# Kernel tuning notes

Measured on AMD Instinct MI355X. Metric: run time of the kernel, lower is better.

## Reference

```python
import math
import jax, jax.numpy as jnp
from jax import lax


D_MODEL = 1024
BATCH = 2
SEQ = 8192
DEPTH = 2
DEC_BATCH = 128
DEC_SEQ = 8
PAST_LEN = 8192

N_A_LAYERS = DEPTH // 2
N_B_LAYERS = DEPTH - N_A_LAYERS
GLA_HEADS = 4
GLA_DK = D_MODEL // 2 // GLA_HEADS
GLA_DV = D_MODEL // GLA_HEADS
GLA_RANK = 16
GLA_TAU = 16.0
GLA_CHUNK = 64
IN_A_COLS = 2 * GLA_HEADS * GLA_DK + 2 * GLA_HEADS * GLA_DV + GLA_RANK
SWA_HEADS = 16
SWA_KV_HEADS = 4
SWA_GROUP = SWA_HEADS // SWA_KV_HEADS
SWA_HEAD_DIM = 64
WINDOW = 128
REL_BUCKETS = 32
REL_MAX_DIST = 128
D_FF = 4 * D_MODEL
PLE_DIM = 256
EPS = 1e-6


def rmsnorm(x, gain):
    xf = x.astype(jnp.float32)
    xf = xf * lax.rsqrt(jnp.mean(xf * xf, axis=-1, keepdims=True) + EPS)
    return (xf * gain.astype(jnp.float32)).astype(x.dtype)


def rel_bucket(d):
    max_exact = REL_BUCKETS // 2
    df = jnp.maximum(d, 1).astype(jnp.float32)
    large = max_exact + (jnp.log(df / max_exact) / math.log(REL_MAX_DIST / max_exact)
                         * (REL_BUCKETS - max_exact)).astype(jnp.int32)
    large = jnp.minimum(large, REL_BUCKETS - 1)
    return jnp.where(d < max_exact, d, large)


def gla_recurrence(q, k, v, lg, s0):
    b, s = q.shape[:2]
    c = GLA_CHUNK if s % GLA_CHUNK == 0 else s
    nc = s // c

    def to_chunks(t):
        return t.reshape(b, nc, c, GLA_HEADS, t.shape[-1]).transpose(1, 0, 3, 2, 4)

    causal = jnp.tril(jnp.ones((c, c), bool))[:, :, None]

    def step(state, inp):
        qc, kc, vc, lc = [t.astype(jnp.float32) for t in inp]
        bc = jnp.cumsum(lc, axis=-2)
        diff = bc[:, :, :, None, :] - bc[:, :, None, :, :]
        decay = jnp.where(causal, jnp.exp(jnp.where(causal, diff, 0.0)), 0.0)
        attn = jnp.einsum('bhid,bhjd,bhijd->bhij', qc, kc, decay)
        o = jnp.einsum('bhij,bhje->bhie', attn, vc) + jnp.einsum('bhid,bhde->bhie', qc * jnp.exp(bc), state)
        last = bc[:, :, -1:, :]
        new_state = (jnp.exp(last[:, :, 0, :])[..., None] * state
                     + jnp.einsum('bhjd,bhje->bhde', kc * jnp.exp(last - bc), vc))
        return new_state, o

    s_fin, o = lax.scan(step, s0.astype(jnp.float32),
                        (to_chunks(q), to_chunks(k), to_chunks(v), to_chunks(lg)))
    o = o.transpose(1, 0, 3, 2, 4).reshape(b, s, GLA_HEADS, GLA_DV)
    return o, s_fin


def gla_mixer(hn, s0, w_in, w_a2, b_a2, o_gain, w_out):
    b, s, _ = hn.shape
    nq = GLA_HEADS * GLA_DK
    nv = GLA_HEADS * GLA_DV
    proj = hn @ w_in
    q, k, v, g, a = jnp.split(proj, [nq, 2 * nq, 2 * nq + nv, 2 * nq + 2 * nv], axis=-1)
    lg = jax.nn.log_sigmoid((a @ w_a2 + b_a2).astype(jnp.float32)) / GLA_TAU
    o, s_fin = gla_recurrence(q.reshape(b, s, GLA_HEADS, GLA_DK) * GLA_DK ** -0.5,
                              k.reshape(b, s, GLA_HEADS, GLA_DK),
                              v.reshape(b, s, GLA_HEADS, GLA_DV),
                              lg.reshape(b, s, GLA_HEADS, GLA_DK), s0)
    o = rmsnorm(o.astype(hn.dtype), o_gain).reshape(b, s, nv)
    return (o * jax.nn.silu(g)) @ w_out, s_fin.astype(hn.dtype)


def swa_core(q, k, v, qpos, kpos, rel_bias, sinks):
    n, nq = qpos.shape
    nk = kpos.shape[1]
    d = qpos[:, :, None] - kpos[:, None, :]
    valid = (d >= 0) & (d < WINDOW) & (kpos[:, None, :] >= 0)
    bias = rel_bias.astype(jnp.float32).T[:, rel_bucket(jnp.maximum(d, 0))]
    bias = bias.reshape(SWA_KV_HEADS, SWA_GROUP, n, nq, nk).transpose(2, 0, 1, 3, 4)
    logits = jnp.einsum('bnqhgd,bnshd->bnhgqs', q, k).astype(jnp.float32) * SWA_HEAD_DIM ** -0.5 + bias
    logits = jnp.where(valid[None, :, None, None], logits, -jnp.inf)
    sink = sinks.astype(jnp.float32).reshape(SWA_KV_HEADS, SWA_GROUP)[:, :, None, None]
    m = jnp.maximum(jnp.max(logits, axis=-1, keepdims=True), sink)
    e = jnp.exp(logits - m)
    p = e / (jnp.sum(e, axis=-1, keepdims=True) + jnp.exp(sink - m))
    return jnp.einsum('bnhgqs,bnshd->bnqhgd', p.astype(v.dtype), v)


def swa_mixer(hn, k_new, v_new, past_k, past_v, w_q, w_o, sinks, rel_bias):
    b, s, _ = hn.shape
    q = (hn @ w_q).reshape(b, s, SWA_KV_HEADS, SWA_GROUP, SWA_HEAD_DIM)
    if past_k is None:
        nb = s // WINDOW
        q = q.reshape(b, nb, WINDOW, SWA_KV_HEADS, SWA_GROUP, SWA_HEAD_DIM)

        def band(t):
            tb = jnp.concatenate([jnp.zeros_like(t[:, :WINDOW]), t], axis=1)
            tb = tb.reshape(b, nb + 1, WINDOW, SWA_KV_HEADS, SWA_HEAD_DIM)
            return jnp.concatenate([tb[:, :-1], tb[:, 1:]], axis=2)

        kb, vb = band(k_new), band(v_new)
        qpos = jnp.arange(s, dtype=jnp.int32).reshape(nb, WINDOW)
        kpos = ((jnp.arange(nb, dtype=jnp.int32)[:, None] - 1) * WINDOW
                + jnp.arange(2 * WINDOW, dtype=jnp.int32)[None, :])
    else:
        n_past = past_k.shape[1]
        kb = jnp.concatenate([past_k, k_new], axis=1)[:, None]
        vb = jnp.concatenate([past_v, v_new], axis=1)[:, None]
        q = q[:, None]
        qpos = (PAST_LEN + jnp.arange(s, dtype=jnp.int32))[None]
        kpos = (PAST_LEN - n_past + jnp.arange(n_past + s, dtype=jnp.int32))[None]
    o = swa_core(q, kb, vb, qpos, kpos, rel_bias, sinks)
    return o.reshape(b, s, SWA_HEADS * SWA_HEAD_DIM) @ w_o


def sq_relu_mlp(hn, w_up, w_down):
    return jnp.square(jax.nn.relu(hn @ w_up)) @ w_down


def trunk(x, p, gla_state, past_k, past_v, w):
    h = x
    b, s, _ = x.shape
    gla_states = []
    k_sh = v_sh = None
    for i in range(DEPTH):
        hn = rmsnorm(h, w['norm_mix'][i])
        if i < N_A_LAYERS:
            y, s_fin = gla_mixer(hn, gla_state[i], w['w_in_a'][i], w['w_a2'][i], w['b_a2'][i],
                                 w['gla_o_gain'][i], w['w_out_a'][i])
            gla_states.append(s_fin)
        else:
            j = i - N_A_LAYERS
            y = swa_mixer(hn, k_sh, v_sh, past_k, past_v, w['w_q_b'][j], w['w_o_b'][j],
                          w['sinks'][j], w['rel_bias'])
        h = h + y
        h = h + sq_relu_mlp(rmsnorm(h, w['norm_mlp'][i]), w['w_up'][i], w['w_down'][i])
        gate = jax.nn.sigmoid(rmsnorm(h, w['norm_ple'][i]) @ w['w_ple_gate'][i])
        h = h + gate * (p[i] @ w['w_ple'][i])
        if i == N_A_LAYERS - 1:
            kv = rmsnorm(h, w['norm_kv']) @ w['w_kv']
            k_sh, v_sh = jnp.split(kv, 2, axis=-1)
            k_sh = k_sh.reshape(b, s, SWA_KV_HEADS, SWA_HEAD_DIM)
            v_sh = v_sh.reshape(b, s, SWA_KV_HEADS, SWA_HEAD_DIM)
    y = rmsnorm(h, w['norm_final'])
    if past_k is None:
        keep = min(WINDOW, s)
        new_k, new_v = k_sh[:, s - keep:], v_sh[:, s - keep:]
    else:
        n_past = past_k.shape[1]
        new_k = jnp.concatenate([past_k, k_sh], axis=1)[:, -n_past:]
        new_v = jnp.concatenate([past_v, v_sh], axis=1)[:, -n_past:]
    return y, jnp.stack(gla_states), new_k, new_v


def setup_inputs(seed: int = 0) -> dict:
    key = jax.random.key(seed)
    ks = iter(jax.random.split(key, 32))

    def nrm(shape, scale):
        return jax.random.normal(next(ks), shape, jnp.float32) * scale

    def gain(shape):
        return 1.0 + nrm(shape, 0.02)

    n_win = min(WINDOW, PAST_LEN)
    return {
        'x_prompt': nrm((BATCH, SEQ, D_MODEL), 1.0),
        'x_sample': nrm((DEC_BATCH, DEC_SEQ, D_MODEL), 1.0),
        'state_gla': nrm((N_A_LAYERS, DEC_BATCH, GLA_HEADS, GLA_DK, GLA_DV), 0.5),
        'cache_win_k': nrm((DEC_BATCH, n_win, SWA_KV_HEADS, SWA_HEAD_DIM), 1.0),
        'cache_win_v': nrm((DEC_BATCH, n_win, SWA_KV_HEADS, SWA_HEAD_DIM), 1.0),
        'p_prompt': nrm((DEPTH, BATCH, SEQ, PLE_DIM), 1.0),
        'p_sample': nrm((DEPTH, DEC_BATCH, DEC_SEQ, PLE_DIM), 1.0),
        'norm_mix': gain((DEPTH, D_MODEL)),
        'norm_mlp': gain((DEPTH, D_MODEL)),
        'norm_ple': gain((DEPTH, D_MODEL)),
        'norm_kv': gain((D_MODEL,)),
        'norm_final': gain((D_MODEL,)),
        'w_in_a': nrm((N_A_LAYERS, D_MODEL, IN_A_COLS), D_MODEL ** -0.5),
        'w_a2': nrm((N_A_LAYERS, GLA_RANK, GLA_HEADS * GLA_DK), GLA_RANK ** -0.5),
        'b_a2': nrm((N_A_LAYERS, GLA_HEADS * GLA_DK), 0.1),
        'gla_o_gain': gain((N_A_LAYERS, GLA_DV)),
        'w_out_a': nrm((N_A_LAYERS, GLA_HEADS * GLA_DV, D_MODEL), (GLA_HEADS * GLA_DV) ** -0.5),
        'w_kv': nrm((D_MODEL, 2 * SWA_KV_HEADS * SWA_HEAD_DIM), D_MODEL ** -0.5),
        'w_q_b': nrm((N_B_LAYERS, D_MODEL, SWA_HEADS * SWA_HEAD_DIM), D_MODEL ** -0.5),
        'w_o_b': nrm((N_B_LAYERS, SWA_HEADS * SWA_HEAD_DIM, D_MODEL), (SWA_HEADS * SWA_HEAD_DIM) ** -0.5),
        'sinks': nrm((N_B_LAYERS, SWA_HEADS), 0.5),
        'rel_bias': nrm((REL_BUCKETS, SWA_HEADS), 0.5),
        'w_up': nrm((DEPTH, D_MODEL, D_FF), D_MODEL ** -0.5),
        'w_down': nrm((DEPTH, D_FF, D_MODEL), D_FF ** -0.5),
        'w_ple': nrm((DEPTH, PLE_DIM, D_MODEL), PLE_DIM ** -0.5),
        'w_ple_gate': nrm((DEPTH, D_MODEL, D_MODEL), D_MODEL ** -0.5),
    }


def reference(x_prompt, x_sample, state_gla, cache_win_k, cache_win_v, p_prompt, p_sample,
              norm_mix, norm_mlp, norm_ple, norm_kv, norm_final,
              w_in_a, w_a2, b_a2, gla_o_gain, w_out_a,
              w_kv, w_q_b, w_o_b, sinks, rel_bias,
              w_up, w_down, w_ple, w_ple_gate):
    w = dict(norm_mix=norm_mix, norm_mlp=norm_mlp, norm_ple=norm_ple, norm_kv=norm_kv,
             norm_final=norm_final, w_in_a=w_in_a, w_a2=w_a2, b_a2=b_a2, gla_o_gain=gla_o_gain,
             w_out_a=w_out_a, w_kv=w_kv, w_q_b=w_q_b, w_o_b=w_o_b, sinks=sinks, rel_bias=rel_bias,
             w_up=w_up, w_down=w_down, w_ple=w_ple, w_ple_gate=w_ple_gate)
    b = x_prompt.shape[0]
    gla0_prompt = jnp.zeros((N_A_LAYERS, b, GLA_HEADS, GLA_DK, GLA_DV), x_prompt.dtype)
    y_prompt, state_gla_prompt, cache_win_k_prompt, cache_win_v_prompt = trunk(
        x_prompt, p_prompt, gla0_prompt, None, None, w)
    y_sample, state_gla_sample, cache_win_k_sample, cache_win_v_sample = trunk(
        x_sample, p_sample, state_gla, cache_win_k, cache_win_v, w)
    return (y_prompt, y_sample, state_gla_prompt, state_gla_sample,
            cache_win_k_prompt, cache_win_v_prompt, cache_win_k_sample, cache_win_v_sample)
```

## Files before the change

### kernel.hip

```cpp
#include <hip/hip_runtime.h>
#include <hip/hip_cooperative_groups.h>
#include <cstdio>
#include <cstdint>
namespace cg = cooperative_groups;

#define LAS __attribute__((address_space(3)))
#define GAS __attribute__((address_space(1)))
typedef unsigned short bf16_t;
typedef short bf16x8 __attribute__((ext_vector_type(8)));
typedef short s16x4 __attribute__((ext_vector_type(4)));
typedef float f32x4 __attribute__((ext_vector_type(4)));
typedef float f32x2 __attribute__((ext_vector_type(2)));
typedef unsigned u32x4 __attribute__((ext_vector_type(4)));
typedef unsigned u32x2 __attribute__((ext_vector_type(2)));

#ifndef MK_SPLIT
#define MK_SPLIT 0
#endif

constexpr int DM = 1024, SEQ = 8192, NBATCH = 2, MP = NBATCH * SEQ, SB = 128, SS = 8, MS = SB * SS, M = MP + MS, NPAN = M / 256;
constexpr int NQK = 512, NV = 1024, N_IN = 3584, FF = 4096, PLE = 256, NKVQ = 1536, IN_A_COLS = 3088;
constexpr int NCHUNK = 128, NBH = 8, NCH_ALL = NBH * NCHUNK;
constexpr float EPS = 1e-6f, LOG2E = 1.4426950408889634f;
constexpr int HID_SPLIT = 51;
// ... 554 lines not shown
        if (!OUT) {
#pragma unroll
            for (int dt = 0; dt < 8; ++dt)
#pragma unroll
                for (int t = 0; t < 2; ++t) { u32x2 w; w.x = pk2(S[dt][t][0], S[dt][t][1]); w.y = pk2(S[dt][t][2], S[dt][t][3]);
                    *(u32x2*)(US + ((size_t)item * 256 + 16 * (2 * wave + t) + l15) * 128 + 16 * dt + 4 * g) = w; }
            if (tid < 128) DVS[(size_t)item * 128 + tid] = fexp(lsum);
        }
    }
}
template <int NSTEP>
__device__ __forceinline__ void gla_scan(bf16_t* UT, const float* DV, float* state_out, int gtid, int gthreads) {
    for (int idx = gtid; idx < NBH * 256 * 64; idx += gthreads) {
        const int bh = idx >> 14, rem = idx & 16383, e = rem >> 6, dp = rem & 63;
        unsigned* base = (unsigned*)UT + (size_t)bh * NSTEP * 16384 + e * 64 + dp;
        const float* dv = DV + (size_t)bh * NSTEP * 128 + 2 * dp;
        float s0 = 0.f, s1 = 0.f;
        for (int c0 = 0; c0 < NSTEP; c0 += 32) {
            unsigned uu[32]; f32x2 dd[32];
#pragma unroll
            for (int k = 0; k < 32; ++k) { uu[k] = base[(size_t)(c0 + k) * 16384]; dd[k] = *(const f32x2*)(dv + (size_t)(c0 + k) * 128); }
#pragma unroll
            for (int k = 0; k < 32; ++k) { base[(size_t)(c0 + k) * 16384] = pk2(s0, s1); s0 = dd[k].x * s0 + bflo(uu[k]); s1 = dd[k].y * s1 + bfhi(uu[k]); }
        }
        (void)state_out;
    }
}
__device__ __forceinline__ void gla_sample_pair(LAS unsigned char* lds, int base_item, const bf16_t* Q1, const bf16_t* K1, const bf16_t* V1, const bf16_t* G1, const bf16_t* LGp,
                                                const float* S0in, float* Sout, const float* ogain, bf16_t* OG, int tid) {
    const int hb = tid >> 8, t = tid & 255, item = base_item + hb, sb = item >> 2, h = item & 3; const size_t r0 = (size_t)MP + sb * 8;
    LAS float* qaT = (LAS float*)(lds + hb * 16384);
    LAS float* qsT = qaT + 1024, *kdT = qsT + 1024, *dvs = kdT + 1024, *att = dvs + 128, *red = att + 64;
    if (t < 128) { const int d = t; float bcv[8], s = 0.f;
#pragma unroll
        for (int i = 0; i < 8; ++i) { s += bf2f(LGp[(r0 + i) * NQK + h * 128 + d]); bcv[i] = s; }
#pragma unroll
        for (int i = 0; i < 8; ++i) { const float qv = bf2f(Q1[(r0 + i) * NQK + h * 128 + d]), kv = bf2f(K1[(r0 + i) * NQK + h * 128 + d]);
            qaT[d * 8 + i] = qv * fexp(bcv[i] - bcv[7]); qsT[d * 8 + i] = qv * fexp(bcv[i]); kdT[d * 8 + i] = kv * fexp(bcv[7] - bcv[i]); }
        dvs[d] = fexp(bcv[7]); }
    __syncthreads();
    if (t < 64) { const int i = t >> 3, j = t & 7; float s = 0.f;
        for (int d = 0; d < 128; ++d) s += qaT[d * 8 + i] * kdT[d * 8 + j];
        att[t] = (j <= i) ? s : 0.f; }
    __syncthreads();
    const int e = t; float v[8], o[8];
#pragma unroll
    for (int j = 0; j < 8; ++j) { v[j] = bf2f(V1[(r0 + j) * NV + h * 256 + e]); o[j] = 0.f; }
    const float* S0 = S0in + ((size_t)item * 128) * 256 + e; float* SO = Sout + ((size_t)item * 128) * 256 + e;
    for (int d0 = 0; d0 < 128; d0 += 32) { float sv[32];
#pragma unroll
        for (int k = 0; k < 32; ++k) sv[k] = __builtin_nontemporal_load(S0 + (size_t)(d0 + k) * 256);
#pragma unroll
        for (int k = 0; k < 32; ++k) { const int d = d0 + k; const f32x4 qa = *(LAS f32x4*)(qsT + d * 8), qb = *(LAS f32x4*)(qsT + d * 8 + 4), ka = *(LAS f32x4*)(kdT + d * 8), kb = *(LAS f32x4*)(kdT + d * 8 + 4);
            o[0] += qa.x * sv[k]; o[1] += qa.y * sv[k]; o[2] += qa.z * sv[k]; o[3] += qa.w * sv[k]; o[4] += qb.x * sv[k]; o[5] += qb.y * sv[k]; o[6] += qb.z * sv[k]; o[7] += qb.w * sv[k];
            __builtin_nontemporal_store(dvs[d] * sv[k] + ((ka.x * v[0] + ka.y * v[1]) + (ka.z * v[2] + ka.w * v[3])) + ((kb.x * v[4] + kb.y * v[5]) + (kb.z * v[6] + kb.w * v[7])), SO + (size_t)d * 256); }
    }
#pragma unroll
    for (int i = 0; i < 8; ++i)
#pragma unroll
        for (int j = 0; j <= i; ++j) o[i] += att[i * 8 + j] * v[j];
    const int wv = t >> 6;
#pragma unroll
    for (int i = 0; i < 8; ++i) { const float s = wave_sum(o[i] * o[i]); if ((t & 63) == 0) red[i * 4 + wv] = s; }
    __syncthreads();
    const float gn = ogain[e];
#pragma unroll
    for (int i = 0; i < 8; ++i) { const f32x4 rr = *(LAS f32x4*)(red + i * 4); const float rms = frsq(((rr.x + rr.y) + (rr.z + rr.w)) * (1.f / 256.f) + EPS);
        const size_t off = (r0 + i) * NV + h * 256 + e; const float gv = bf2f(G1[off]);
        OG[off] = (bf16_t)(pk2(o[i] * rms * gn * gv * fsigmoid(gv), 0.f) & 0xffffu); }
    __syncthreads();
}

constexpr int VT_LD = 72;
struct AttnP { const bf16_t* KV; const bf16_t* Qb; bf16_t* AO; const float* pk; const float* pv; float* ock; float* ocv; const float* sinks; const float* relb; };
constexpr int ATT_BUF = 32768 + 256 * VT_LD * 2 + 2048;
struct AttnRegs { u32x4 a[12]; };
#define ATT_DECODE(item) const bool smp = (item) >= 512; int b, kh, qblk, sb = 0; \
    if (!smp) { b = (item) >> 8; kh = ((item) >> 6) & 3; qblk = (item) & 63; } else { const int it_ = (item) - 512; sb = it_ >> 2; kh = it_ & 3; b = 0; qblk = 1; } \
    const long s0 = (long)b * SEQ + (long)qblk * 128; (void)s0; (void)sb
__device__ __forceinline__ void attn_load(int item, const AttnP& P, AttnRegs& R, int tid) {
    ATT_DECODE(item);
    if (!smp) {
#pragma unroll
        for (int j = 0; j < 4; ++j) { const int i = tid + NTHREADS * j, row = i >> 3, ch = i & 7; u32x4 wk = {0u, 0u, 0u, 0u}, wv = {0u, 0u, 0u, 0u};
            if (qblk > 0 || row >= 128) { const bf16_t* src = P.KV + (size_t)(s0 - 128 + row) * 512 + kh * 64 + ch * 8; wk = *(const u32x4*)src; wv = *(const u32x4*)(src + 256); }
            R.a[j] = wk; R.a[4 + j] = wv; }
    } else {
#pragma unroll
        for (int j = 0; j < 3; ++j) { const int i = tid + NTHREADS * j, row = i >> 3, ch = i & 7;
            u32x4 z = {0u, 0u, 0u, 0u}; R.a[4 * j] = z; R.a[4 * j + 1] = z; R.a[4 * j + 2] = z; R.a[4 * j + 3] = z;
            if (row < 128) { const size_t so = ((size_t)(sb * 128 + row) * 4 + kh) * 64 + ch * 8;
                R.a[4 * j] = *(const u32x4*)(P.pk + so); R.a[4 * j + 1] = *(const u32x4*)(P.pk + so + 4); R.a[4 * j + 2] = *(const u32x4*)(P.pv + so); R.a[4 * j + 3] = *(const u32x4*)(P.pv + so + 4); }
            else if (row < 136) { const bf16_t* src = P.KV + (size_t)(MP + sb * 8 + row - 128) * 512 + kh * 64 + ch * 8; R.a[4 * j] = *(const u32x4*)src; R.a[4 * j + 1] = *(const u32x4*)(src + 256); } }
    }
}
__device__ __forceinline__ void attn_stage(LAS unsigned char* lds, int item, const AttnP& P, const AttnRegs& R, int tid) {
    LAS unsigned char* Kt = lds; LAS bf16_t* Vt = (LAS bf16_t*)(lds + 32768); LAS float* bias2 = (LAS float*)(lds + 32768 + 256 * VT_LD * 2);
    ATT_DECODE(item);
    if (!smp) {
#pragma unroll
        for (int j = 0; j < 4; ++j) { const int i = tid + NTHREADS * j, row = i >> 3, ch = i & 7;
            *(LAS u32x4*)(Kt + row * 128 + ((ch ^ (row & 7)) << 4)) = R.a[j]; *(LAS u32x4*)(Vt + row * VT_LD + ch * 8) = R.a[4 + j]; }
    } else {
#pragma unroll
        for (int j = 0; j < 3; ++j) { const int i = tid + NTHREADS * j, row = i >> 3, ch = i & 7;
            if (i < 144 * 8) { u32x4 wk = R.a[4 * j], wv = R.a[4 * j + 1];
                if (row < 128) { const f32x4 k0 = __builtin_bit_cast(f32x4, R.a[4 * j]), k1 = __builtin_bit_cast(f32x4, R.a[4 * j + 1]), v0 = __builtin_bit_cast(f32x4, R.a[4 * j + 2]), v1 = __builtin_bit_cast(f32x4, R.a[4 * j + 3]);
                    wk = pg8::pack8(k0, k1); wv = pg8::pack8(v0, v1);
                    if (row >= 8) { const size_t oo = ((size_t)(sb * 128 + row - 8) * 4 + kh) * 64 + ch * 8;
                        __builtin_nontemporal_store(k0, (f32x4*)(P.ock + oo)); __builtin_nontemporal_store(k1, (f32x4*)(P.ock + oo + 4)); __builtin_nontemporal_store(v0, (f32x4*)(P.ocv + oo)); __builtin_nontemporal_store(v1, (f32x4*)(P.ocv + oo + 4)); } }
                *(LAS u32x4*)(Kt + row * 128 + ((ch ^ (row & 7)) << 4)) = wk; *(LAS u32x4*)(Vt + row * VT_LD + ch * 8) = wv; } }
    }
    { const int hl = tid >> 7, dist = tid & 127; int bk = dist;
      if (dist >= 16) { bk = 16 + (int)(__logf((float)dist * (1.f / 16.f)) * (16.f / 2.0794415416798357f)); bk = bk > 31 ? 31 : bk; }
      bias2[tid] = P.relb[bk * 16 + kh * 4 + hl] * LOG2E; }
}
__device__ __forceinline__ void attn_compute(LAS unsigned char* lds, int item, const AttnP& P, int lane, int wave) {
    LAS unsigned char* Kt = lds; LAS bf16_t* Vt = (LAS bf16_t*)(lds + 32768); LAS float* bias2 = (LAS float*)(lds + 32768 + 256 * VT_LD * 2);
    ATT_DECODE(item);
    const int l15 = lane & 15, g = lane >> 4, q = l15 >> 2, p = l15 & 3;
    const int ntq = smp ? (wave < 2 ? 1 : 0) : 4;
    for (int tq = 0; tq < ntq; ++tq) {
        const int qtile = smp ? 0 : (wave & 1) * 4 + tq;
        int hl_q, ioff; size_t qrow;
        if (!smp) { hl_q = wave >> 1; ioff = l15; qrow = (size_t)(s0 + 16 * qtile + l15); }
        else { hl_q = 2 * wave + (l15 >> 3); ioff = l15 & 7; qrow = (size_t)MP + sb * 8 + (l15 & 7); }
        const bf16_t* qp = P.Qb + qrow * DM + (kh * 4 + hl_q) * 64 + 8 * g;
        const bf16x8 Qf0 = *(const bf16x8*)qp, Qf1 = *(const bf16x8*)(qp + 32);
        f32x4 st[9];
#pragma unroll
        for (int j = 0; j < 9; ++j) { const int row = 16 * (qtile + j) + l15; const LAS unsigned char* kr = Kt + row * 128;
            const bf16x8 K0 = *(const LAS bf16x8*)(kr + ((g ^ (row & 7)) << 4)), K1f = *(const LAS bf16x8*)(kr + (((4 + g) ^ (row & 7)) << 4));
            f32x4 a = {0.f, 0.f, 0.f, 0.f};
            a = __builtin_amdgcn_mfma_f32_16x16x32_bf16(K0, Qf0, a, 0, 0, 0); a = __builtin_amdgcn_mfma_f32_16x16x32_bf16(K1f, Qf1, a, 0, 0, 0);
            st[j] = a; }
        const float sink2 = P.sinks[kh * 4 + hl_q] * LOG2E;
        float mx = sink2;
#pragma unroll
        for (int j = 0; j < 9; ++j)
#pragma unroll
            for (int r = 0; r < 4; ++r) { const int dist = 128 + ioff - 16 * j - 4 * g - r; const bool ok = (dist >= 0) && (dist < 128) && (smp || qblk > 0 || (16 * (qtile + j) + 4 * g + r) >= 128);
                const float v = ok ? st[j][r] + bias2[hl_q * 128 + (dist & 127)] : -INFINITY; st[j][r] = v; mx = fmaxf(mx, v); }
        mx = fmaxf(mx, __shfl_xor(mx, 16)); mx = fmaxf(mx, __shfl_xor(mx, 32));
        float sum = 0.f;
#pragma unroll
        for (int j = 0; j < 9; ++j)
#pragma unroll
            for (int r = 0; r < 4; ++r) { const float e = __builtin_amdgcn_exp2f(st[j][r] - mx); st[j][r] = e; sum += e; }
        sum += __shfl_xor(sum, 16); sum += __shfl_xor(sum, 32);
        const float inv = frcp(sum + __builtin_amdgcn_exp2f(sink2 - mx));
        f32x4 o[4];
#pragma unroll
        for (int dt = 0; dt < 4; ++dt) o[dt] = (f32x4){0.f, 0.f, 0.f, 0.f};
#pragma unroll
        for (int kk = 0; kk < 5; ++kk) {
            u32x4 pw; pw.x = pk2(st[2 * kk][0], st[2 * kk][1]); pw.y = pk2(st[2 * kk][2], st[2 * kk][3]);
            if (kk < 4) { pw.z = pk2(st[2 * kk + 1][0], st[2 * kk + 1][1]); pw.w = pk2(st[2 * kk + 1][2], st[2 * kk + 1][3]); } else { pw.z = 0u; pw.w = 0u; }
            const bf16x8 Pf = __builtin_bit_cast(bf16x8, pw);
            const LAS bf16_t* v0p = Vt + (16 * (qtile + 2 * kk) + 4 * g + q) * VT_LD + 4 * p;
#pragma unroll
            for (int dt = 0; dt < 4; ++dt) { const s16x4 lo = trd(v0p + 16 * dt); const s16x4 hi = (kk < 4) ? trd(v0p + 16 * VT_LD + 16 * dt) : (s16x4){0, 0, 0, 0};
                o[dt] = __builtin_amdgcn_mfma_f32_16x16x32_bf16(cat8(lo, hi), Pf, o[dt], 0, 0, 0); }
        }
        { bf16_t* op = P.AO + qrow * DM + (kh * 4 + hl_q) * 64 + 4 * g;
#pragma unroll
          for (int dt = 0; dt < 4; ++dt) { u32x2 w; w.x = pk2(o[dt][0] * inv, o[dt][1] * inv); w.y = pk2(o[dt][2] * inv, o[dt][3] * inv); *(u32x2*)(op + 16 * dt) = w; } }
    }
}


#define XB_TMO      128
#define XB_XCNT(j)  (256  + 64 * (j))
#define XB_XSUB(j)  (1280 + 64 * (j))
#define XB_XGEN(j)  (2304 + 64 * (j))
#define XB_TOP      3328
#define XB_TOPGEN   3392
#define XCD_BAR_WORDS 3456
#define XB_SPIN_CAP (1u << 20)
__device__ __forceinline__ unsigned xb_ld(unsigned* p)              { return __hip_atomic_load(p, __ATOMIC_RELAXED, __HIP_MEMORY_SCOPE_AGENT); }
__device__ __forceinline__ unsigned xb_add(unsigned* p, unsigned v) { return __hip_atomic_fetch_add(p, v, __ATOMIC_RELAXED, __HIP_MEMORY_SCOPE_AGENT); }
__device__ __forceinline__ unsigned xb_xcc_id() { return (unsigned)__builtin_amdgcn_s_getreg((3 << 11) | 20) & 0xFu; }
#define XB_SPIN(cond, bar) do { unsigned _sp = 0; while (cond) { __builtin_amdgcn_s_sleep(1); \
    if ((++_sp & 255u) == 0u) { if (xb_ld(&(bar)[XB_TMO])) break; if (_sp > XB_SPIN_CAP) { atomicAdd(&(bar)[XB_TMO], 1u); break; } } } } while (0)
struct XcdBarrier { unsigned* bar; unsigned x; volatile LAS unsigned* st; };
__device__ __forceinline__ XcdBarrier xcd_barrier_post(unsigned* bar, volatile LAS unsigned* st) {
    XcdBarrier b; b.bar = bar; b.x = xb_xcc_id(); b.st = st;
    if (threadIdx.x == 0) (void)xb_add(&bar[XB_XCNT(b.x)], 1u);
    return b;
}
__device__ __forceinline__ void xcd_barrier_complete(unsigned* bar, unsigned x, unsigned& nloc, unsigned& nx) {
    const unsigned G = gridDim.x * gridDim.y * gridDim.z;
    unsigned sum, cnt, mine, sp = 0u;
    for (;;) {
        sum = 0u; cnt = 0u; mine = 0u;
#pragma unroll
        for (unsigned j = 0; j < 16; ++j) { const unsigned c = xb_ld(&bar[XB_XCNT(j)]); sum += c; cnt += (c > 0u) ? 1u : 0u; mine = (j == x) ? c : mine; }
        if (sum == G) break;
        __builtin_amdgcn_s_sleep(1);
        if ((++sp & 255u) == 0u) { if (xb_ld(&bar[XB_TMO])) break; if (sp > XB_SPIN_CAP) { atomicAdd(&bar[XB_TMO], 1u); break; } }
    }
    nloc = mine > 0u ? mine : 1u; nx = cnt > 0u ? cnt : 1u;
}
__device__ __forceinline__ void xcd_barrier(const XcdBarrier& b) {
    asm volatile("s_waitcnt vmcnt(0)" ::: "memory");
    __syncthreads();
    if (threadIdx.x == 0) {
        unsigned* bar = b.bar;
        __builtin_amdgcn_s_waitcnt(0);
        unsigned nloc = b.st[0], nx = b.st[1];
        if (nloc == 0u) { xcd_barrier_complete(bar, b.x, nloc, nx); b.st[0] = nloc; b.st[1] = nx; }
        const unsigned old = xb_add(&bar[XB_XSUB(b.x)], 1u);
        const unsigned gen = old / nloc;
        if (old + 1u == (gen + 1u) * nloc) {
            __builtin_amdgcn_fence(__ATOMIC_RELEASE, "agent");
            asm volatile("s_waitcnt vmcnt(0)" ::: "memory");
            const unsigned og = xb_add(&bar[XB_TOP], 1u);
            const unsigned tg = og / nx;
            if (og + 1u == (tg + 1u) * nx) xb_add(&bar[XB_TOPGEN], 1u);
            else XB_SPIN(xb_ld(&bar[XB_TOPGEN]) == tg, bar);
            __builtin_amdgcn_fence(__ATOMIC_ACQUIRE, "agent");
            xb_add(&bar[XB_XGEN(b.x)], 1u);
            asm volatile("s_waitcnt vmcnt(0)" ::: "memory");
        } else {
            XB_SPIN(xb_ld(&bar[XB_XGEN(b.x)]) == gen, bar);
            __builtin_amdgcn_fence(__ATOMIC_ACQUIRE, "agent");
            asm volatile("s_waitcnt vmcnt(0)" ::: "memory");
        }
    }
    __syncthreads();
}

__global__ void __launch_bounds__(NTHREADS, 2) yoco_fwd(Args args) {
    extern __shared__ __attribute__((aligned(16))) unsigned char lds_raw[];
    LAS unsigned char* lds = (LAS unsigned char*)lds_raw;
    const int tid = threadIdx.x, lane = tid & 63, wave = __builtin_amdgcn_readfirstlane(tid >> 6), G = gridDim.x, bx = blockIdx.x;
    const int gw = bx * NWAVES + wave, NGW = G * NWAVES;
    typedef const __attribute__((address_space(4))) Args* KArgsP;
    const KArgsP kp0 = (KArgsP)__builtin_amdgcn_kernarg_segment_ptr();
#define KARG(field) ({ KArgsP q_ = kp0; asm volatile("" : "+s"(q_)); q_->field; })
#define ws KARG(ws)
#define out KARG(out)
#define x_prompt KARG(in[0])
#define x_sample KARG(in[1])
#define state_gla KARG(in[2])
#define cache_k KARG(in[3])
#define cache_v KARG(in[4])
#define p_prompt KARG(in[5])
#define p_sample KARG(in[6])
#define norm_mix KARG(in[7])
#define norm_mlp KARG(in[8])
#define norm_ple KARG(in[9])
#define norm_kv KARG(in[10])
#define norm_final KARG(in[11])
#define w_in_a KARG(in[12])
#define w_a2 KARG(in[13])
#define b_a2 KARG(in[14])
#define gla_o_gain KARG(in[15])
#define w_out_a KARG(in[16])
#define w_kv KARG(in[17])
#define w_q_b KARG(in[18])
#define w_o_b KARG(in[19])
#define sinks KARG(in[20])
#define rel_bias KARG(in[21])
#define w_up KARG(in[22])
#define w_down KARG(in[23])
#define w_ple KARG(in[24])
#define w_ple_gate KARG(in[25])
#define W_IN ((bf16_t*)(ws + WS_W_IN))
#define W_OUT ((bf16_t*)(ws + WS_W_OUT))
#define W_KVQ ((bf16_t*)(ws + WS_W_KVQ))
#define W_O ((bf16_t*)(ws + WS_W_O))
#define XB ((bf16_t*)(ws + WS_XB))
#define PB ((bf16_t*)(ws + WS_PB))
#define Q1 ((bf16_t*)(ws + WS_Q1))
#define K1 ((bf16_t*)(ws + WS_K1))
#define V1 ((bf16_t*)(ws + WS_V1))
#define G1 ((bf16_t*)(ws + WS_G1))
#define HIDA ((bf16_t*)(ws + WS_R1))
#define H3B ((bf16_t*)(ws + WS_R1))
#define R3 ((bf16_t*)(ws + WS_R3))
#define HIDS (R3 + (size_t)(64 - HID_SPLIT) * 256 * FF)
#define KVR ((bf16_t*)(ws + WS_KVR))
#define PLQ ((bf16_t*)(ws + WS_PLQ))
#define SSQ0 ((float*)(ws + WS_SSQ))
#define SSQ1 ((float*)(ws + WS_SSQ) + (size_t)M * 16)
#define DV ((float*)(ws + WS_DV))
#define H (out + O_Y)
#define UT ((bf16_t*)(out + O_Y))
    cg::grid_group grid = cg::this_grid();
    volatile LAS unsigned* bst = (volatile LAS unsigned*)(lds + LDS_BYTES - 64);
    if (tid < 2) bst[tid] = 0u;
    __syncthreads();
    XcdBarrier xbar; xbar.bar = nullptr; xbar.x = 0; xbar.st = bst;
#if !MK_SPLIT
    xbar = xcd_barrier_post((unsigned*)(ws + WS_CTL), bst);
#endif
    const int lo = KARG(ph_lo), hi = KARG(ph_hi);
#define IN(k) (lo <= (k) && (k) < hi)
#define SEAM(k) do { if (IN(k) && IN((k) + 1)) { if (MK_SPLIT) grid.sync(); else xcd_barrier(xbar); } } while (0)
    if (lo < 0) grid.sync();

    if (IN(0)) {
        LAS float* scr = (LAS float*)(lds + wave * 16384);
#define TJ_LIST(X) \
        X(w_in_a, IN_A_COLS, DM, 512, W_IN, norm_mix, 0.08838834764831845f)                                     \
        X(w_in_a + 512, IN_A_COLS, DM, 2560, W_IN + (size_t)512 * DM, norm_mix, 1.f)                            \
        X(w_out_a, DM, DM, DM, W_OUT, (const float*)nullptr, 1.f) \
        X(w_up, FF, DM, FF, (bf16_t*)(ws + WS_W_UP0), norm_mlp, 1.f) \
        X(w_up + (size_t)DM * FF, FF, DM, FF, (bf16_t*)(ws + WS_W_UP1), norm_mlp + DM, 1.f) \
        X(w_down, DM, FF, DM, (bf16_t*)(ws + WS_W_DN0), (const float*)nullptr, 1.f) \
        X(w_down + (size_t)DM * FF, DM, FF, DM, (bf16_t*)(ws + WS_W_DN1), (const float*)nullptr, 1.f) \
        X(w_ple_gate, DM, DM, DM, (bf16_t*)(ws + WS_W_G0), norm_ple, 1.f) \
        X(w_ple_gate + (size_t)DM * DM, DM, DM, DM, (bf16_t*)(ws + WS_W_G1), norm_ple + DM, 1.f) \
        X(w_ple, DM, PLE, DM, (bf16_t*)(ws + WS_W_P0), (const float*)nullptr, 1.f) \
        X(w_ple + (size_t)PLE * DM, DM, PLE, DM, (bf16_t*)(ws + WS_W_P1), (const float*)nullptr, 1.f) \
        X(w_kv, 512, DM, 512, W_KVQ, norm_kv, 1.f) \
        X(w_q_b, DM, DM, DM, W_KVQ + (size_t)512 * DM, norm_mix + DM, 0.125f * LOG2E)                          \
        X(w_o_b, DM, DM, DM, W_O, (const float*)nullptr, 1.f)
#define TJ_COUNT(W, LDW, KK, NCOLS, DST, GAIN, SCALE) + ((KK) / 64) * ((NCOLS) / 32)
        constexpr int TJ_TOTAL = 0 TJ_LIST(TJ_COUNT);
#define TJ_DECODE(WP, LDW, KK, NCOLS, DSTP, GAINP, SCALEV) if (!done_ && r_ < ((KK) / 64) * ((NCOLS) / 32)) { jt_.src = (WP); jt_.ldw = (LDW); jt_.kk = (KK); jt_.nblk = (NCOLS) / 32; jt_.dst = (DSTP); jt_.gain = (GAINP); jt_.scale = (SCALEV); jt_.item = r_; done_ = true; } else if (!done_) r_ -= ((KK) / 64) * ((NCOLS) / 32);
#define TJ_GET(JOUT, it) do { int r_ = (it); bool done_ = false; TJob jt_; jt_.src = nullptr; jt_.ldw = 0; jt_.kk = 0; jt_.nblk = 1; jt_.dst = nullptr; jt_.gain = nullptr; jt_.scale = 1.f; jt_.item = 0; TJ_LIST(TJ_DECODE) JOUT = jt_; } while (0)
        { float ra_[32], rb_[32]; TJob Ja, Jb; int it = gw;
          if (it < TJ_TOTAL) { TJ_GET(Ja, it); p0_tload(Ja, ra_, lane); }
          while (it < TJ_TOTAL) {
              const int it1 = it + NGW; if (it1 < TJ_TOTAL) { TJ_GET(Jb, it1); p0_tload(Jb, rb_, lane); }
              p0_tfinish(Ja, ra_, scr, lane);
              if (it1 >= TJ_TOTAL) break;
              const int it2 = it1 + NGW; if (it2 < TJ_TOTAL) { TJ_GET(Ja, it2); p0_tload(Ja, ra_, lane); }
              p0_tfinish(Jb, rb_, scr, lane);
              it = it2; } }
#undef TJ_LIST
#undef TJ_COUNT
#undef TJ_DECODE
#undef TJ_GET
        for (int idx = bx * NTHREADS + tid; idx < 512 * 256; idx += G * NTHREADS) { const int n = idx >> 8, k4 = (idx & 255) * 4; float wa[16];
#pragma unroll
            for (int r = 0; r < 16; ++r) wa[r] = w_a2[r * 512 + n];
            f32x4 wr_[4][4];
#pragma unroll
            for (int kk = 0; kk < 4; ++kk)
#pragma unroll
                for (int q4 = 0; q4 < 4; ++q4) wr_[kk][q4] = *((const f32x4*)(w_in_a + (size_t)(k4 + kk) * IN_A_COLS + 3072) + q4);
            const f32x4 gn4 = *(const f32x4*)(norm_mix + k4);
            float o4[4];
#pragma unroll
            for (int kk = 0; kk < 4; ++kk) { float sacc = 0.f;
#pragma unroll
                for (int q4 = 0; q4 < 4; ++q4) sacc += (wr_[kk][q4].x * wa[4 * q4] + wr_[kk][q4].y * wa[4 * q4 + 1]) + (wr_[kk][q4].z * wa[4 * q4 + 2] + wr_[kk][q4].w * wa[4 * q4 + 3]);
                o4[kk] = sacc * gn4[kk]; }
            u32x2 o; o.x = pk2(o4[0], o4[1]); o.y = pk2(o4[2], o4[3]);
            *(u32x2*)(W_IN + (size_t)(3072 + n) * DM + k4) = o; }
        for (int grp = bx; grp < M / 64; grp += G)
#pragma unroll 1
          for (int half = 0; half < 2; ++half) { const int m0 = 64 * grp + 8 * wave + 4 * half; f32x4 v[4][4]; float s[4];
#pragma unroll
            for (int q = 0; q < 4; ++q) { const int m = m0 + q; const float* xr = m < MP ? x_prompt + (size_t)m * DM : x_sample + (size_t)(m - MP) * DM;
#pragma unroll
                for (int j = 0; j < 4; ++j) v[q][j] = __builtin_nontemporal_load((const f32x4*)xr + lane + 64 * j); }
#pragma unroll
            for (int q = 0; q < 4; ++q) { const int m = m0 + q; float ss = 0.f;
#pragma unroll
                for (int j = 0; j < 4; ++j) { ss += (v[q][j].x * v[q][j].x + v[q][j].y * v[q][j].y) + (v[q][j].z * v[q][j].z + v[q][j].w * v[q][j].w);
                    u32x2 w; w.x = pk2(v[q][j].x, v[q][j].y); w.y = pk2(v[q][j].z, v[q][j].w); *((u32x2*)(XB + (size_t)m * DM) + lane + 64 * j) = w; }
                s[q] = wave_sum(ss);
                if (lane < 4) *(f32x4*)(SSQ0 + ssq_idx(lane, m, 0)) = (f32x4){lane == 0 ? s[q] : 0.f, 0.f, 0.f, 0.f}; } }
        for (int m0 = gw * 8; m0 < M; m0 += NGW * 8) { f32x4 v[8];
#pragma unroll
            for (int q = 0; q < 8; ++q) { const int m = m0 + q; v[q] = *((const f32x4*)(m < MP ? p_prompt + (size_t)m * PLE : p_sample + (size_t)(m - MP) * PLE) + lane); }
#pragma unroll
            for (int q = 0; q < 8; ++q) { u32x2 w; w.x = pk2(v[q].x, v[q].y); w.y = pk2(v[q].z, v[q].w); *((u32x2*)(PB + (size_t)(m0 + q) * PLE) + lane) = w; } }
    }
    SEAM(0);
    if (IN(1)) { pg8::Gemm g{XB, XB, NPAN, W_IN, M, N_IN, DM}; pg8::StaticOrder S; S.init(M, N_IN, G, bx);
        pg8::EpiIn E{Q1, K1, V1, G1, KVR, SSQ0, b_a2}; pg8::gemm_phase(lds, g, S, E); }
    SEAM(1);
    if (IN(2)) {
        for (int base = bx * 2; base < SB * 4; base += G * 2) gla_sample_pair(lds, base, Q1, K1, V1, G1, KVR, state_gla, out + O_SS, gla_o_gain, R3, tid);
        gla_super_phase<false>(lds, G, bx, nullptr, K1, V1, nullptr, KVR, UT, DV, nullptr, nullptr, nullptr, tid, lane, wave);
    }
    SEAM(2);
    if (IN(3)) gla_scan<NSUP>(UT, DV, out + O_SP, bx * NTHREADS + tid, G * NTHREADS);
    SEAM(3);
    if (IN(4)) { gla_super_phase<true>(lds, G, bx, Q1, K1, V1, G1, KVR, UT, nullptr, gla_o_gain, R3, out + O_SP, tid, lane, wave); }
    SEAM(4);
    if (IN(5)) {
        { pg8::Gemm g{R3, R3, NPAN, W_OUT, MP, DM, DM}; pg8::StaticOrder S; S.init(MP, DM, G, bx); pg8::EpiRes<false> E{nullptr, nullptr, XB, XB, SSQ1, 1.f}; pg8::gemm_phase(lds, g, S, E); }
        { pg8::Gemm g{PB, PB, NPAN, (const bf16_t*)(ws + WS_W_P0), MP, DM, PLE}; pg8::StaticOrder S; S.init(MP, DM, G, bx); pg8::EpiPl E{PLQ}; pg8::gemm_phase(lds, g, S, E); }
        { mg::MRes<false> E{nullptr, XB, XB, SSQ1, 1.f}; mg::mini_gemm(lds, R3 + (size_t)MP * DM, W_OUT, DM, DM, G, bx, E); }
        { mg::MPl E{PLQ, nullptr}; mg::mini_gemm(lds, PB + (size_t)MP * PLE, (const bf16_t*)(ws + WS_W_P0), DM, PLE, G, bx, E); }
    }
    SEAM(5);
    if (IN(6)) { { pg8::Gemm g{XB, XB, NPAN, (const bf16_t*)(ws + WS_W_UP0), MP, FF, DM}; pg8::StaticOrder S; S.init(MP, FF, G, bx); pg8::EpiUp E{HIDA, R3, SSQ1}; pg8::gemm_phase(lds, g, S, E); }
        { mg::MUp E{HIDS, SSQ1, nullptr}; mg::mini_gemm(lds, XB + (size_t)MP * DM, (const bf16_t*)(ws + WS_W_UP0), FF, DM, G, bx, E); } }
    SEAM(6);
    if (IN(7)) { { pg8::Gemm g{HIDA, R3, HID_SPLIT, (const bf16_t*)(ws + WS_W_DN0), MP, DM, FF}; pg8::StaticOrder S; S.init(MP, DM, G, bx); pg8::EpiRes<false> E{nullptr, nullptr, XB, XB, SSQ0, 1.f}; pg8::gemm_phase(lds, g, S, E); }
        { mg::MRes<false> E{nullptr, XB, XB, SSQ0, 1.f}; mg::mini_gemm(lds, HIDS, (const bf16_t*)(ws + WS_W_DN0), DM, FF, G, bx, E); } }
    SEAM(7);
    if (IN(8)) { { pg8::Gemm g{XB, XB, NPAN, (const bf16_t*)(ws + WS_W_G0), MP, DM, DM}; pg8::StaticOrder S; S.init(MP, DM, G, bx); pg8::EpiGate<false> E{nullptr, XB, PLQ, H3B, SSQ0, SSQ1, 1.f}; pg8::gemm_phase(lds, g, S, E); }
        { mg::MGate<false> E{nullptr, XB, PLQ, H3B, SSQ0, SSQ1, 1.f}; mg::mini_gemm(lds, XB + (size_t)MP * DM, (const bf16_t*)(ws + WS_W_G0), DM, DM, G, bx, E); } }
    SEAM(8);
    if (IN(9)) { pg8::Gemm g{H3B, H3B, NPAN, W_KVQ, M, NKVQ, DM}; pg8::StaticOrder S; S.init(M, NKVQ, G, bx);
        pg8::EpiKvq E{KVR, PLQ, SSQ1, out + O_CKP, out + O_CVP, out + O_CKS, out + O_CVS}; pg8::gemm_phase(lds, g, S, E); }
    SEAM(9);
    if (IN(10)) {
        const AttnP AP{KVR, PLQ, R3, cache_k, cache_v, out + O_CKS, out + O_CVS, sinks, rel_bias};
        { AttnRegs AR; int buf = 0;
          if (bx < 1024) { attn_load(bx, AP, AR, tid); attn_stage(lds, bx, AP, AR, tid); }
          LDS_BAR();
          for (int it = bx; it < 1024; it += G) { const int nx = it + G;
              if (nx < 1024) attn_load(nx, AP, AR, tid);
              attn_compute(lds + buf * ATT_BUF, it, AP, lane, wave);
              if (nx < 1024) attn_stage(lds + (buf ^ 1) * ATT_BUF, nx, AP, AR, tid);
              LDS_BAR(); buf ^= 1; } }
        for (int m0 = gw * 8; m0 < M; m0 += NGW * 8) { f32x4 v[8];
#pragma unroll
            for (int q = 0; q < 8; ++q) { const int m = m0 + q; v[q] = *((const f32x4*)(m < MP ? p_prompt + (size_t)(MP + m) * PLE : p_sample + (size_t)(MS + m - MP) * PLE) + lane); }
#pragma unroll
            for (int q = 0; q < 8; ++q) { u32x2 w; w.x = pk2(v[q].x, v[q].y); w.y = pk2(v[q].z, v[q].w); *((u32x2*)(PB + (size_t)(m0 + q) * PLE) + lane) = w; } }
    }
    SEAM(10);
    if (IN(11)) {
        { pg8::Gemm g{R3, R3, NPAN, W_O, MP, DM, DM}; pg8::StaticOrder S; S.init(MP, DM, G, bx); pg8::EpiRes<false> E{nullptr, nullptr, H3B, XB, SSQ0, 1.f}; pg8::gemm_phase(lds, g, S, E); }
        { pg8::Gemm g{PB, PB, NPAN, (const bf16_t*)(ws + WS_W_P1), MP, DM, PLE}; pg8::StaticOrder S; S.init(MP, DM, G, bx); pg8::EpiPl E{PLQ}; pg8::gemm_phase(lds, g, S, E); }
        { mg::MRes<false> E{nullptr, H3B, XB, SSQ0, 1.f}; mg::mini_gemm(lds, R3 + (size_t)MP * DM, W_O, DM, DM, G, bx, E); }
        { mg::MPl E{PLQ, nullptr}; mg::mini_gemm(lds, PB + (size_t)MP * PLE, (const bf16_t*)(ws + WS_W_P1), DM, PLE, G, bx, E); }
    }
    SEAM(11);
    if (IN(12)) { { pg8::Gemm g{XB, XB, NPAN, (const bf16_t*)(ws + WS_W_UP1), MP, FF, DM}; pg8::StaticOrder S; S.init(MP, FF, G, bx); pg8::EpiUp E{HIDA, R3, SSQ0}; pg8::gemm_phase(lds, g, S, E); }
        { mg::MUp E{HIDS, SSQ0, nullptr}; mg::mini_gemm(lds, XB + (size_t)MP * DM, (const bf16_t*)(ws + WS_W_UP1), FF, DM, G, bx, E); } }
    SEAM(12);
    if (IN(13)) { { pg8::Gemm g{HIDA, R3, HID_SPLIT, (const bf16_t*)(ws + WS_W_DN1), MP, DM, FF}; pg8::StaticOrder S; S.init(MP, DM, G, bx); pg8::EpiRes<false> E{nullptr, nullptr, XB, XB, SSQ1, 1.f}; pg8::gemm_phase(lds, g, S, E); }
        { mg::MRes<false> E{nullptr, XB, XB, SSQ1, 1.f}; mg::mini_gemm(lds, HIDS, (const bf16_t*)(ws + WS_W_DN1), DM, FF, G, bx, E); } }
    SEAM(13);
    if (IN(14)) { { pg8::Gemm g{XB, XB, NPAN, (const bf16_t*)(ws + WS_W_G1), MP, DM, DM}; pg8::StaticOrder S; S.init(MP, DM, G, bx); pg8::EpiGate<false> E{nullptr, XB, PLQ, H3B, SSQ1, SSQ0, 1.f}; pg8::gemm_phase(lds, g, S, E); }
        { mg::MGate<false> E{nullptr, XB, PLQ, H3B, SSQ1, SSQ0, 1.f}; mg::mini_gemm(lds, XB + (size_t)MP * DM, (const bf16_t*)(ws + WS_W_G1), DM, DM, G, bx, E); } }
    SEAM(14);
    if (IN(15)) {
        f32x4 gn[4];
#pragma unroll
        for (int j = 0; j < 4; ++j) gn[j] = *((const f32x4*)norm_final + lane + 64 * j);
        for (int m0 = gw * 4; m0 < M; m0 += NGW * 4) { u32x2 w[4][4]; float r[4];
#pragma unroll
            for (int q = 0; q < 4; ++q) { r[q] = row_r(SSQ0, m0 + q);
#pragma unroll
                for (int j = 0; j < 4; ++j) w[q][j] = *((const u32x2*)(H3B + (size_t)(m0 + q) * DM) + lane + 64 * j); }
#pragma unroll
            for (int q = 0; q < 4; ++q)
#pragma unroll
                for (int j = 0; j < 4; ++j) { const f32x4 v = {bflo(w[q][j].x), bfhi(w[q][j].x), bflo(w[q][j].y), bfhi(w[q][j].y)};
                    __builtin_nontemporal_store(v * r[q] * gn[j], (f32x4*)(H + (size_t)(m0 + q) * DM) + lane + 64 * j); } }
    }
#undef IN
#undef SEAM
}
#undef ws
#undef out
#undef x_prompt
#undef x_sample
#undef state_gla
#undef cache_k
#undef cache_v
#undef p_prompt
#undef p_sample
#undef norm_mix
#undef norm_mlp
#undef norm_ple
#undef norm_kv
#undef norm_final
#undef w_in_a
#undef w_a2
#undef b_a2
#undef gla_o_gain
#undef w_out_a
#undef w_kv
#undef w_q_b
#undef w_o_b
#undef sinks
#undef rel_bias
#undef w_up
#undef w_down
#undef w_ple
#undef w_ple_gate
#undef W_IN
#undef W_OUT
#undef W_KVQ
#undef W_O
#undef XB
#undef PB
#undef Q1
#undef K1
#undef V1
#undef G1
#undef HIDA
#undef H3B
#undef R3
#undef HIDS
#undef KVR
#undef PLQ
#undef SSQ0
#undef SSQ1
#undef DV
#undef H
#undef UT
#undef KARG

extern "C" void kernel_launch(void* const* d_in, const int* in_sizes, int n_in, void* d_out, int out_size, void* d_ws, size_t ws_size, hipStream_t stream) {
    static int grid = 0;
    if (grid == 0) {
        if (n_in != 26 || (size_t)out_size != O_END || ws_size < WS_END) { fprintf(stderr, "kernel_launch: unexpected shapes (n_in %d out %d ws %zu need %zu)\n", n_in, out_size, ws_size, (size_t)WS_END); grid = -1; return; }
        int dev = 0, cus = 0, per_cu = 0;
        hipGetDevice(&dev); hipDeviceGetAttribute(&cus, hipDeviceAttributeMultiprocessorCount, dev);
        hipFuncSetAttribute((const void*)yoco_fwd, hipFuncAttributeMaxDynamicSharedMemorySize, LDS_BYTES);
        hipOccupancyMaxActiveBlocksPerMultiprocessor(&per_cu, (const void*)yoco_fwd, NTHREADS, LDS_BYTES);
        if (per_cu < 1) { fprintf(stderr, "kernel_launch: occupancy query says %d blocks per CU\n", per_cu); per_cu = 1; }
        (void)hipGetLastError();
        grid = cus * 1;
    }
    if (grid < 0) return;
    if (hipMemsetAsync((char*)d_ws + WS_CTL, 0, 65536, stream) != hipSuccess) { fprintf(stderr, "kernel_launch: memset failed\n"); return; }
    Args a{};
    for (int i = 0; i < 26; ++i) a.in[i] = (const float*)d_in[i];
    a.out = (float*)d_out; a.ws = (unsigned char*)d_ws;
#if MK_SPLIT
    for (int ph = 0; ph < 16; ++ph) { a.ph_lo = ph; a.ph_hi = ph + 1; hipLaunchKernelGGL(yoco_fwd, dim3(grid), dim3(NTHREADS), LDS_BYTES, stream, a); }
#else
    a.ph_lo = 0; a.ph_hi = 16;
    void* kargs[] = {&a};
    hipError_t e = hipLaunchCooperativeKernel((const void*)yoco_fwd, dim3(grid), dim3(NTHREADS), kargs, LDS_BYTES, stream);
    if (e != hipSuccess) fprintf(stderr, "cooperative launch failed: %s (grid %d)\n", hipGetErrorString(e), grid);
#endif
}
```

Measured before the change: 1.255 ms.

## Defer weight transposes into idle tail blocks of later GEMM phases

The phase-0 weight transpose/conversion work is split into three lists. Only the weights needed by the first GEMMs are converted up front. The rest run after the input-projection GEMM and the KVQ GEMM, on blocks that received no tile in the last wave. This shortens the serial prologue by filling GEMM tail-imbalance slack, but it risks lengthening those phases if the idle blocks cannot absorb the work, and it depends on the deferred weights only being read after those seams.

```diff
diff --git a/kernel.hip b/kernel.hip
--- a/kernel.hip
+++ b/kernel.hip
@@ -880,38 +880,36 @@
 
     if (IN(0)) {
         LAS float* scr = (LAS float*)(lds + wave * 16384);
-#define TJ_LIST(X) \
+#define TJ_LIST_A(X) \
         X(w_in_a, IN_A_COLS, DM, 512, W_IN, norm_mix, 0.08838834764831845f)                                     \
         X(w_in_a + 512, IN_A_COLS, DM, 2560, W_IN + (size_t)512 * DM, norm_mix, 1.f)                            \
+        X(w_up, FF, DM, FF, (bf16_t*)(ws + WS_W_UP0), norm_mlp, 1.f) \
+        X(w_down, DM, FF, DM, (bf16_t*)(ws + WS_W_DN0), (const float*)nullptr, 1.f)
+#define TJ_LIST_B(X) \
         X(w_out_a, DM, DM, DM, W_OUT, (const float*)nullptr, 1.f) \
-        X(w_up, FF, DM, FF, (bf16_t*)(ws + WS_W_UP0), norm_mlp, 1.f) \
-        X(w_up + (size_t)DM * FF, FF, DM, FF, (bf16_t*)(ws + WS_W_UP1), norm_mlp + DM, 1.f) \
-        X(w_down, DM, FF, DM, (bf16_t*)(ws + WS_W_DN0), (const float*)nullptr, 1.f) \
-        X(w_down + (size_t)DM * FF, DM, FF, DM, (bf16_t*)(ws + WS_W_DN1), (const float*)nullptr, 1.f) \
         X(w_ple_gate, DM, DM, DM, (bf16_t*)(ws + WS_W_G0), norm_ple, 1.f) \
-        X(w_ple_gate + (size_t)DM * DM, DM, DM, DM, (bf16_t*)(ws + WS_W_G1), norm_ple + DM, 1.f) \
         X(w_ple, DM, PLE, DM, (bf16_t*)(ws + WS_W_P0), (const float*)nullptr, 1.f) \
-        X(w_ple + (size_t)PLE * DM, DM, PLE, DM, (bf16_t*)(ws + WS_W_P1), (const float*)nullptr, 1.f) \
         X(w_kv, 512, DM, 512, W_KVQ, norm_kv, 1.f) \
         X(w_q_b, DM, DM, DM, W_KVQ + (size_t)512 * DM, norm_mix + DM, 0.125f * LOG2E)                          \
-        X(w_o_b, DM, DM, DM, W_O, (const float*)nullptr, 1.f)
-#define TJ_COUNT(W, LDW, KK, NCOLS, DST, GAIN, SCALE) + ((KK) / 64) * ((NCOLS) / 32)
-        constexpr int TJ_TOTAL = 0 TJ_LIST(TJ_COUNT);
+        X(w_up + (size_t)DM * FF, FF, DM, FF, (bf16_t*)(ws + WS_W_UP1), norm_mlp + DM, 1.f)
+#define TJ_LIST_C(X) \
+        X(w_o_b, DM, DM, DM, W_O, (const float*)nullptr, 1.f) \
+        X(w_ple_gate + (size_t)DM * DM, DM, DM, DM, (bf16_t*)(ws + WS_W_G1), norm_ple + DM, 1.f) \
+        X(w_ple + (size_t)PLE * DM, DM, PLE, DM, (bf16_t*)(ws + WS_W_P1), (const float*)nullptr, 1.f) \
+        X(w_down + (size_t)DM * FF, DM, FF, DM, (bf16_t*)(ws + WS_W_DN1), (const float*)nullptr, 1.f)
+#define TJ_COUNT(WP, LDW, KK, NCOLS, DSTP, GAINP, SCALEV) + ((KK) / 64) * ((NCOLS) / 32)
 #define TJ_DECODE(WP, LDW, KK, NCOLS, DSTP, GAINP, SCALEV) if (!done_ && r_ < ((KK) / 64) * ((NCOLS) / 32)) { jt_.src = (WP); jt_.ldw = (LDW); jt_.kk = (KK); jt_.nblk = (NCOLS) / 32; jt_.dst = (DSTP); jt_.gain = (GAINP); jt_.scale = (SCALEV); jt_.item = r_; done_ = true; } else if (!done_) r_ -= ((KK) / 64) * ((NCOLS) / 32);
-#define TJ_GET(JOUT, it) do { int r_ = (it); bool done_ = false; TJob jt_; jt_.src = nullptr; jt_.ldw = 0; jt_.kk = 0; jt_.nblk = 1; jt_.dst = nullptr; jt_.gain = nullptr; jt_.scale = 1.f; jt_.item = 0; TJ_LIST(TJ_DECODE) JOUT = jt_; } while (0)
-        { float ra_[32], rb_[32]; TJob Ja, Jb; int it = gw;
-          if (it < TJ_TOTAL) { TJ_GET(Ja, it); p0_tload(Ja, ra_, lane); }
-          while (it < TJ_TOTAL) {
-              const int it1 = it + NGW; if (it1 < TJ_TOTAL) { TJ_GET(Jb, it1); p0_tload(Jb, rb_, lane); }
-              p0_tfinish(Ja, ra_, scr, lane);
-              if (it1 >= TJ_TOTAL) break;
-              const int it2 = it1 + NGW; if (it2 < TJ_TOTAL) { TJ_GET(Ja, it2); p0_tload(Ja, ra_, lane); }
-              p0_tfinish(Jb, rb_, scr, lane);
-              it = it2; } }
-#undef TJ_LIST
-#undef TJ_COUNT
-#undef TJ_DECODE
-#undef TJ_GET
+#define TJ_GET(LIST, JOUT, it) do { int r_ = (it); bool done_ = false; TJob jt_; jt_.src = nullptr; jt_.ldw = 0; jt_.kk = 0; jt_.nblk = 1; jt_.dst = nullptr; jt_.gain = nullptr; jt_.scale = 1.f; jt_.item = 0; LIST(TJ_DECODE) JOUT = jt_; } while (0)
+#define TJ_RUN(LIST, w_, nw_) do { constexpr int TOT_ = 0 LIST(TJ_COUNT); LAS float* scr_ = (LAS float*)(lds + wave * 16384); float ra_[32], rb_[32]; TJob Ja, Jb; int it = (w_); \
+          if (it >= 0) { if (it < TOT_) { TJ_GET(LIST, Ja, it); p0_tload(Ja, ra_, lane); } \
+          while (it < TOT_) { \
+              const int it1 = it + (nw_); if (it1 < TOT_) { TJ_GET(LIST, Jb, it1); p0_tload(Jb, rb_, lane); } \
+              p0_tfinish(Ja, ra_, scr_, lane); \
+              if (it1 >= TOT_) break; \
+              const int it2 = it1 + (nw_); if (it2 < TOT_) { TJ_GET(LIST, Ja, it2); p0_tload(Ja, ra_, lane); } \
+              p0_tfinish(Jb, rb_, scr_, lane); \
+              it = it2; } } } while (0)
+        TJ_RUN(TJ_LIST_A, gw, NGW);
         for (int idx = bx * NTHREADS + tid; idx < 512 * 256; idx += G * NTHREADS) { const int n = idx >> 8, k4 = (idx & 255) * 4; float wa[16];
 #pragma unroll
             for (int r = 0; r < 16; ++r) wa[r] = w_a2[r * 512 + n];
@@ -951,7 +949,9 @@
     }
     SEAM(0);
     if (IN(1)) { pg8::Gemm g{XB, XB, NPAN, W_IN, M, N_IN, DM}; pg8::StaticOrder S; S.init(M, N_IN, G, bx);
-        pg8::EpiIn E{Q1, K1, V1, G1, KVR, SSQ0, b_a2}; pg8::gemm_phase(lds, g, S, E); }
+        pg8::EpiIn E{Q1, K1, V1, G1, KVR, SSQ0, b_a2}; pg8::gemm_phase(lds, g, S, E);
+        { const int idle0 = (NPAN * (N_IN / 256)) % G;
+          if (idle0 > 0 && G > idle0) TJ_RUN(TJ_LIST_B, bx >= idle0 ? (bx - idle0) * NWAVES + wave : -1, (G - idle0) * NWAVES); else TJ_RUN(TJ_LIST_B, gw, NGW); } }
     SEAM(1);
     if (IN(2)) {
         for (int base = bx * 2; base < SB * 4; base += G * 2) gla_sample_pair(lds, base, Q1, K1, V1, G1, KVR, state_gla, out + O_SS, gla_o_gain, R3, tid);
@@ -979,7 +979,9 @@
         { mg::MGate<false> E{nullptr, XB, PLQ, H3B, SSQ0, SSQ1, 1.f}; mg::mini_gemm(lds, XB + (size_t)MP * DM, (const bf16_t*)(ws + WS_W_G0), DM, DM, G, bx, E); } }
     SEAM(8);
     if (IN(9)) { pg8::Gemm g{H3B, H3B, NPAN, W_KVQ, M, NKVQ, DM}; pg8::StaticOrder S; S.init(M, NKVQ, G, bx);
-        pg8::EpiKvq E{KVR, PLQ, SSQ1, out + O_CKP, out + O_CVP, out + O_CKS, out + O_CVS}; pg8::gemm_phase(lds, g, S, E); }
+        pg8::EpiKvq E{KVR, PLQ, SSQ1, out + O_CKP, out + O_CVP, out + O_CKS, out + O_CVS}; pg8::gemm_phase(lds, g, S, E);
+        { const int idle0 = (NPAN * (NKVQ / 256)) % G;
+          if (idle0 > 0 && G > idle0) TJ_RUN(TJ_LIST_C, bx >= idle0 ? (bx - idle0) * NWAVES + wave : -1, (G - idle0) * NWAVES); else TJ_RUN(TJ_LIST_C, gw, NGW); } }
     SEAM(9);
     if (IN(10)) {
         const AttnP AP{KVR, PLQ, R3, cache_k, cache_v, out + O_CKS, out + O_CVS, sinks, rel_bias};
```

New measurement: 1.244 ms. Within noise of the previous version (-0.9%).
